# Kernel optimization log

Measured on AMD Instinct MI355X. Metric: run time of the kernel, lower is better.

Reference implementation:

```python
"""One inference step of a hybrid diffusion / flow-matching backbone (DEPTH layers).

Each layer runs two parallel token mixers on one adaLN-modulated RMS-normalised input:
  A) FNet Fourier mixing over 4 channel groups (real part of the orthonormal DFT over positions x group
     channels; latent positions are the 2-D grid rows x GRID_W columns), then a linear map;
  B) bidirectional Mamba-2 SSD with grouped B/C heads, centred depthwise conv on x/B/C, chunked scans
     (one per direction, separate dt / A parameters, summed), SiLU(z) gate and gated RMSNorm,
     then a branch projection.
The branches are merged with per-channel sigmoid gates and one output projection, followed by an
adaLN-modulated squared-ReLU MLP. Residuals are gated by the adaLN gates. One final RMSNorm.

Context tokens are an un-noised prefix: same weights, modulated by c_ctx, reading only context.
Latent SSD scans start from the cached final context scan state of the same direction.

Inputs:
  x_prompt        (BATCH, SEQ, D_MODEL)            context tokens of new requests
  x_sample        (DEC_BATCH, DEC_SEQ, D_MODEL)    noisy latent tokens (grid DEC_SEQ//GRID_W x GRID_W)
  state_ssm_fwd   (DEC_BATCH, DEPTH, N_HEADS, HEAD_DIM, D_STATE)  cached final forward context scan state
  state_ssm_bwd   (DEC_BATCH, DEPTH, N_HEADS, HEAD_DIM, D_STATE)  cached final backward context scan state
  c               (DEC_BATCH, D_MODEL)             conditioning vector of the latent requests
  c_ctx           (D_MODEL,)                       learned context modulation vector
  weights (stacked with leading DEPTH axis)
Output tuple:
  (y_prompt      (BATCH, SEQ, D_MODEL),
   y_sample      (DEC_BATCH, DEC_SEQ, D_MODEL),
   new_state_fwd (BATCH, DEPTH, N_HEADS, HEAD_DIM, D_STATE),
   new_state_bwd (BATCH, DEPTH, N_HEADS, HEAD_DIM, D_STATE))
"""
import jax, jax.numpy as jnp
from jax import lax
import numpy as np

D_MODEL = 1024
BATCH = 32
SEQ = 256
DEPTH = 1
DEC_BATCH = 2
DEC_SEQ = 2048

GRID_W = 64
F_GROUPS = 4
F_GROUP_W = D_MODEL // 4
F_WIDTH = F_GROUPS * F_GROUP_W
D_INNER = 2 * D_MODEL
HEAD_DIM = 64
N_HEADS = D_INNER // HEAD_DIM
N_BC_GROUPS = 4
HEADS_PER_GROUP = N_HEADS // N_BC_GROUPS
D_STATE = 128
CONV_W = 5
CHUNK = 128
D_FF = 4 * D_MODEL
N_BRANCH = 2
N_MOD = 6
D_XBC = D_INNER + 2 * N_BC_GROUPS * D_STATE
D_IN_PROJ = F_WIDTH + D_INNER + D_XBC + 2 * N_HEADS + N_BRANCH * D_MODEL
SPLITS = (F_WIDTH, F_WIDTH + D_INNER, F_WIDTH + D_INNER + D_XBC,
          F_WIDTH + D_INNER + D_XBC + 2 * N_HEADS)
EPS = 1e-6


def rmsnorm(x, g):
    xf = x.astype(jnp.float32)
    y = xf * lax.rsqrt(jnp.mean(xf * xf, axis=-1, keepdims=True) + EPS)
    return (y * g.astype(jnp.float32)).astype(x.dtype)


def dwconv_centred(u, w, b):
    y = lax.conv_general_dilated(
        u, w[:, None, :].astype(u.dtype), window_strides=(1,),
        padding=[(CONV_W // 2, CONV_W // 2)],
        dimension_numbers=('NWC', 'WIO', 'NWC'), feature_group_count=u.shape[-1])
    return y + b.astype(u.dtype)


def fourier_mix(u, grid):
    b, l, _ = u.shape
    uf = u.astype(jnp.float32).reshape(b, l, F_GROUPS, F_GROUP_W)
    if grid:
        rows = l // GRID_W
        uf = uf.reshape(b, rows, GRID_W, F_GROUPS, F_GROUP_W)
        y = jnp.fft.fftn(uf, axes=(1, 2, 4), norm="ortho").real
    else:
        y = jnp.fft.fftn(uf, axes=(1, 3), norm="ortho").real
    return y.reshape(b, l, F_WIDTH).astype(u.dtype)


def ssd_scan(xh, dt, A, Bm, Cm, h0):
    """Chunked Mamba-2 SSD. xh (b,l,H,P), dt (b,l,H), A (H,), Bm/Cm (b,l,G,N), h0 (b,H,P,N); float32."""
    b, l = xh.shape[:2]
    nc = l // CHUNK
    G, R = N_BC_GROUPS, HEADS_PER_GROUP
    x = xh.reshape(b, nc, CHUNK, G, R, HEAD_DIM)
    dtc = dt.reshape(b, nc, CHUNK, G, R)
    acum = jnp.cumsum(dtc * A.reshape(G, R), axis=2)
    xdt = x * dtc[..., None]
    Bc = Bm.reshape(b, nc, CHUNK, G, D_STATE)
    Cc = Cm.reshape(b, nc, CHUNK, G, D_STATE)
    seg = acum[:, :, :, None] - acum[:, :, None, :]
    lower = jnp.tril(jnp.ones((CHUNK, CHUNK), dtype=bool))[:, :, None, None]
    Lmat = jnp.exp(jnp.where(lower, seg, -jnp.inf))
    cb = jnp.einsum('bcign,bcjgn->bcijg', Cc, Bc)
    y_diag = jnp.einsum('bcijg,bcijgr,bcjgrp->bcigrp', cb, Lmat, xdt)
    decay = jnp.exp(acum[:, :, -1:] - acum)
    states = jnp.einsum('bcjgn,bcjgr,bcjgrp->bcgrpn', Bc, decay, xdt)
    chunk_decay = jnp.exp(acum[:, :, -1])

    def step(h, inp):
        s, dcy = inp
        return h * dcy[..., None, None] + s, h

    h0g = h0.reshape(b, G, R, HEAD_DIM, D_STATE)
    h_fin, h_enter = lax.scan(step, h0g, (jnp.moveaxis(states, 1, 0), jnp.moveaxis(chunk_decay, 1, 0)))
    h_enter = jnp.moveaxis(h_enter, 0, 1)
    y_off = jnp.einsum('bcign,bcgrpn,bcigr->bcigrp', Cc, h_enter, jnp.exp(acum))
    y = (y_diag + y_off).reshape(b, l, N_HEADS, HEAD_DIM)
    return y, h_fin.reshape(b, N_HEADS, HEAD_DIM, D_STATE)


def ssd_mixer(z, xbc, dt_raw, h_f0, h_b0, conv_w, conv_b, dt_bias, A_log, D_skip, norm_g):
    f32 = jnp.float32
    b, l, _ = xbc.shape
    xbc = jax.nn.silu(dwconv_centred(xbc, conv_w, conv_b))
    xs, Bm, Cm = jnp.split(xbc, [D_INNER, D_INNER + N_BC_GROUPS * D_STATE], axis=-1)
    xh = xs.astype(f32).reshape(b, l, N_HEADS, HEAD_DIM)
    Bm = Bm.astype(f32).reshape(b, l, N_BC_GROUPS, D_STATE)
    Cm = Cm.astype(f32).reshape(b, l, N_BC_GROUPS, D_STATE)
    dt = jax.nn.softplus(dt_raw.astype(f32).reshape(b, l, 2, N_HEADS) + dt_bias.astype(f32))
    A = -jnp.exp(A_log.astype(f32))
    y_f, h_f = ssd_scan(xh, dt[:, :, 0], A[0], Bm, Cm, h_f0.astype(f32))
    flip = lambda t: jnp.flip(t, axis=1)
    y_b, h_b = ssd_scan(flip(xh), flip(dt[:, :, 1]), A[1], flip(Bm), flip(Cm), h_b0.astype(f32))
    y = y_f + flip(y_b) + xh * D_skip.astype(f32)[:, None]
    y = y.reshape(b, l, D_INNER) * jax.nn.silu(z.astype(f32))
    return rmsnorm(y, norm_g).astype(z.dtype), h_f, h_b


def layer(x, mod, h_f0, h_b0, grid, norm1_g, w_in, w_fourier, conv_w, conv_b, dt_bias, A_log,
          D_skip, ssd_norm_g, w_ssd_out, w_out, norm2_g, w_ff1, w_ff2):
    shift1, scale1, gate1, shift2, scale2, gate2 = [mod[:, k][:, None] for k in range(N_MOD)]
    h = rmsnorm(x, norm1_g) * (1 + scale1) + shift1
    proj = h @ w_in
    u_f, z, xbc, dt_raw, gates = jnp.split(proj, list(SPLITS), axis=-1)
    y_f = fourier_mix(u_f, grid) @ w_fourier
    y_s, h_f, h_b = ssd_mixer(z, xbc, dt_raw, h_f0, h_b0, conv_w, conv_b, dt_bias, A_log,
                              D_skip, ssd_norm_g)
    y_s = y_s @ w_ssd_out
    g_f, g_s = jnp.split(jax.nn.sigmoid(gates), N_BRANCH, axis=-1)
    x = x + gate1 * ((g_f * y_f + g_s * y_s) @ w_out)
    h2 = rmsnorm(x, norm2_g) * (1 + scale2) + shift2
    x = x + gate2 * (jnp.square(jax.nn.relu(h2 @ w_ff1)) @ w_ff2)
    return x, h_f, h_b


def setup_inputs(seed: int = 0) -> dict:
    key = jax.random.key(seed)
    ks = jax.random.split(key, 32)
    f32 = jnp.float32
    nrm = lambda k, shape, s: jax.random.normal(k, shape, f32) * s
    dt0 = jnp.exp(jax.random.uniform(ks[10], (DEPTH, 2, N_HEADS), f32, np.log(1e-3), np.log(1e-1)))
    return {
        "x_prompt": nrm(ks[0], (BATCH, SEQ, D_MODEL), 1.0),
        "x_sample": nrm(ks[1], (DEC_BATCH, DEC_SEQ, D_MODEL), 1.0),
        "state_ssm_fwd": nrm(ks[2], (DEC_BATCH, DEPTH, N_HEADS, HEAD_DIM, D_STATE), 0.1),
        "state_ssm_bwd": nrm(ks[3], (DEC_BATCH, DEPTH, N_HEADS, HEAD_DIM, D_STATE), 0.1),
        "c": nrm(ks[4], (DEC_BATCH, D_MODEL), 1.0),
        "c_ctx": nrm(ks[5], (D_MODEL,), 1.0),
        "w_mod": nrm(ks[6], (DEPTH, D_MODEL, N_MOD * D_MODEL), D_MODEL ** -0.5),
        "b_mod": nrm(ks[7], (DEPTH, N_MOD * D_MODEL), 0.02),
        "norm1_g": 1.0 + nrm(ks[8], (DEPTH, D_MODEL), 0.02),
        "w_in": nrm(ks[9], (DEPTH, D_MODEL, D_IN_PROJ), D_MODEL ** -0.5),
        "w_fourier": nrm(ks[11], (DEPTH, F_WIDTH, D_MODEL), F_WIDTH ** -0.5),
        "conv_w": nrm(ks[12], (DEPTH, CONV_W, D_XBC), CONV_W ** -0.5),
        "conv_b": nrm(ks[13], (DEPTH, D_XBC), 0.02),
        "dt_bias": dt0 + jnp.log(-jnp.expm1(-dt0)),
        "A_log": jnp.log(jax.random.uniform(ks[14], (DEPTH, 2, N_HEADS), f32, 1.0, 16.0)),
        "D_skip": 1.0 + nrm(ks[15], (DEPTH, N_HEADS), 0.1),
        "ssd_norm_g": 1.0 + nrm(ks[16], (DEPTH, D_INNER), 0.02),
        "w_ssd_out": nrm(ks[17], (DEPTH, D_INNER, D_MODEL), D_INNER ** -0.5),
        "w_out": nrm(ks[18], (DEPTH, D_MODEL, D_MODEL), D_MODEL ** -0.5),
        "norm2_g": 1.0 + nrm(ks[19], (DEPTH, D_MODEL), 0.02),
        "w_ff1": nrm(ks[20], (DEPTH, D_MODEL, D_FF), D_MODEL ** -0.5),
        "w_ff2": nrm(ks[21], (DEPTH, D_FF, D_MODEL), D_FF ** -0.5),
        "final_norm_g": 1.0 + nrm(ks[22], (D_MODEL,), 0.02),
    }


def reference(x_prompt, x_sample, state_ssm_fwd, state_ssm_bwd, c, c_ctx, w_mod, b_mod, norm1_g,
              w_in, w_fourier, conv_w, conv_b, dt_bias, A_log, D_skip, ssd_norm_g, w_ssd_out,
              w_out, norm2_g, w_ff1, w_ff2, final_norm_g):
    bp = x_prompt.shape[0]
    xp, xs = x_prompt, x_sample
    zeros = jnp.zeros((bp, N_HEADS, HEAD_DIM, D_STATE), jnp.float32)
    new_f, new_b = [], []
    for i in range(DEPTH):
        mod_ctx = (jax.nn.silu(c_ctx)[None] @ w_mod[i] + b_mod[i]).reshape(1, N_MOD, D_MODEL)
        mod_lat = (jax.nn.silu(c) @ w_mod[i] + b_mod[i]).reshape(c.shape[0], N_MOD, D_MODEL)
        lw = (norm1_g[i], w_in[i], w_fourier[i], conv_w[i], conv_b[i], dt_bias[i], A_log[i],
              D_skip[i], ssd_norm_g[i], w_ssd_out[i], w_out[i], norm2_g[i], w_ff1[i], w_ff2[i])
        xp, hf, hb = layer(xp, mod_ctx, zeros, zeros, False, *lw)
        new_f.append(hf.astype(x_prompt.dtype))
        new_b.append(hb.astype(x_prompt.dtype))
        xs, _, _ = layer(xs, mod_lat, state_ssm_fwd[:, i], state_ssm_bwd[:, i], True, *lw)
    y_prompt = rmsnorm(xp, final_norm_g)
    y_sample = rmsnorm(xs, final_norm_g)
    new_state_fwd = jnp.stack(new_f, axis=1)
    new_state_bwd = jnp.stack(new_b, axis=1)
    return (y_prompt, y_sample, new_state_fwd, new_state_bwd)
```

## Files before the change

### kernel.hip

```cpp
#include <hip/hip_runtime.h>
#include <hip/hip_cooperative_groups.h>
#include <cstdio>
#include <cstdint>
namespace cg = cooperative_groups;

#ifndef PHMASK
#define PHMASK 0xFFFF
#endif
#define PH_ON(n) ((PHMASK >> (n)) & 1)
#ifndef REPEAT_PH
#define REPEAT_PH -1
#endif
#ifndef ONE_LAUNCH
#define ONE_LAUNCH 1
#endif

typedef unsigned short bf16_t;
typedef short bf16x8 __attribute__((ext_vector_type(8)));
typedef float f32x16 __attribute__((ext_vector_type(16)));

#define NT 512
constexpr int T = 12288, TP = 8192;
constexpr int NPH = 13;
constexpr size_t MiB = 1048576;
constexpr size_t WS_WF = 0, WS_WSO = 2 * MiB, WS_WO = 6 * MiB, WS_W1 = 8 * MiB, WS_W2 = 16 * MiB;
constexpr size_t WS_CSC = 24 * MiB, WS_A256 = 24 * MiB + 262144, WS_MOD = 24 * MiB + 524288, WS_DTB = 25 * MiB;
constexpr size_t WS_WIN = 28 * MiB;
constexpr size_t WS_YSB2 = 28 * MiB;
constexpr size_t WS_ZS = 45 * MiB;
constexpr size_t WS_XBC = 93 * MiB;
constexpr size_t WS_Z1P = 93 * MiB;
constexpr size_t WS_Z1S = 125 * MiB;
constexpr size_t WS_YFM = 141 * MiB;
constexpr size_t WS_YSSD = 93 * MiB;
constexpr size_t WS_XT = 165 * MiB;
constexpr size_t WS_CM = 213 * MiB, WS_BM = 225 * MiB, WS_BT = 237 * MiB;
constexpr size_t WS_M = 165 * MiB;
constexpr size_t WS_H2 = 189 * MiB;
constexpr size_t WS_F = 45 * MiB;
constexpr size_t WS_BAR = 249 * MiB;
constexpr size_t WS_END = 250 * MiB;
constexpr size_t DO_GATES = 0, DO_H1 = 48 * MiB, DO_UF = 72 * MiB, DO_APOS = 96 * MiB;
constexpr int LDS_ST = 147456;
constexpr int LDS_BYTES = 147472;

struct Params {
    const float* in[23];
    float* out;
    unsigned char* ws;
    int ph_lo, ph_hi;
};

__device__ __forceinline__ int tid_opaque() { int t = (int)__builtin_amdgcn_workitem_id_x(); asm volatile("" : "+v"(t)); return t; }
typedef __bf16 bf16x2v __attribute__((ext_vector_type(2)));
typedef float f32x2v __attribute__((ext_vector_type(2)));
__device__ __forceinline__ unsigned pk2(float lo, float hi) { f32x2v v = {lo, hi}; bf16x2v b = __builtin_convertvector(v, bf16x2v); return __builtin_bit_cast(unsigned, b); }
__device__ __forceinline__ bf16_t f2bf(float f) { return (bf16_t)(pk2(f, f) & 0xffffu); }
__device__ __forceinline__ float bf2f(bf16_t h) { return __uint_as_float(((unsigned)h) << 16); }
__device__ __forceinline__ float sigmf(float v) { return __builtin_amdgcn_rcpf(1.f + __expf(-v)); }
__device__ __forceinline__ float siluf(float v) { return v * sigmf(v); }
__device__ __forceinline__ int rowmap(int reg, int lane) { return (reg & 3) + 8 * (reg >> 2) + 4 * (lane >> 5); }


#define XB_TMO      128
#define XB_XCNT(j)  (256  + 64 * (j))
#define XB_XSUB(j)  (1280 + 64 * (j))
#define XB_XGEN(j)  (2304 + 64 * (j))
#define XB_TOP      3328
#define XB_TOPGEN   3392
#define XCD_BAR_WORDS 3456
#define XB_SPIN_CAP (1u << 18)
#define LAS __attribute__((address_space(3)))
__device__ __forceinline__ unsigned xb_ld(unsigned* p)              { return __hip_atomic_load(p, __ATOMIC_RELAXED, __HIP_MEMORY_SCOPE_AGENT); }
__device__ __forceinline__ unsigned xb_add(unsigned* p, unsigned v) { return __hip_atomic_fetch_add(p, v, __ATOMIC_RELAXED, __HIP_MEMORY_SCOPE_AGENT); }
__device__ __forceinline__ unsigned xb_xcc_id() { return (unsigned)__builtin_amdgcn_s_getreg((3 << 11) | 20) & 0xFu; }
#define XB_SPIN(cond, bar) do { unsigned _sp = 0; while (cond) { __builtin_amdgcn_s_sleep(1); \
    if ((++_sp & 255u) == 0u) { if (xb_ld(&(bar)[XB_TMO])) break; if (_sp > XB_SPIN_CAP) { atomicAdd(&(bar)[XB_TMO], 1u); break; } } } } while (0)
struct XcdBarrier { unsigned* bar; unsigned x; volatile LAS unsigned* st; };
__device__ __forceinline__ XcdBarrier xcd_barrier_post(unsigned* bar, volatile LAS unsigned* st) {
    XcdBarrier b; b.bar = bar; b.x = xb_xcc_id(); b.st = st;
    if (__builtin_amdgcn_workitem_id_x() == 0) (void)xb_add(&bar[XB_XCNT(b.x)], 1u);
    return b;
}
__device__ __forceinline__ void xcd_barrier_complete(unsigned* bar, unsigned x, unsigned& nloc, unsigned& nx) {
    const unsigned G = gridDim.x * gridDim.y * gridDim.z;
    unsigned sum, cnt, mine, sp = 0u;
    for (;;) {
        sum = 0u; cnt = 0u; mine = 0u;
#pragma unroll
        for (unsigned j = 0; j < 16; ++j) { const unsigned c = xb_ld(&bar[XB_XCNT(j)]); sum += c; cnt += (c > 0u) ? 1u : 0u; mine = (j == x) ? c : mine; }
        if (sum == G) break;
        __builtin_amdgcn_s_sleep(1);
        if ((++sp & 255u) == 0u) { if (xb_ld(&bar[XB_TMO])) break; if (sp > XB_SPIN_CAP) { atomicAdd(&bar[XB_TMO], 1u); break; } }
    }
    nloc = mine > 0u ? mine : 1u; nx = cnt > 0u ? cnt : 1u;
}
__device__ __forceinline__ void xcd_barrier(const XcdBarrier& b) {
    asm volatile("s_waitcnt vmcnt(0)" ::: "memory");
    __syncthreads();
    if (__builtin_amdgcn_workitem_id_x() == 0) {
        unsigned* bar = b.bar;
        __builtin_amdgcn_s_waitcnt(0);
        unsigned nloc = b.st[0], nx = b.st[1];
        if (nloc == 0u) { xcd_barrier_complete(bar, b.x, nloc, nx); b.st[0] = nloc; b.st[1] = nx; }
        const unsigned old = xb_add(&bar[XB_XSUB(b.x)], 1u);
        const unsigned gen = old / nloc;
        if (old + 1u == (gen + 1u) * nloc) {
            __builtin_amdgcn_fence(__ATOMIC_RELEASE, "agent");
            asm volatile("s_waitcnt vmcnt(0)" ::: "memory");
            const unsigned og = xb_add(&bar[XB_TOP], 1u);
            const unsigned tg = og / nx;
            if (og + 1u == (tg + 1u) * nx) xb_add(&bar[XB_TOPGEN], 1u);
            else XB_SPIN(xb_ld(&bar[XB_TOPGEN]) == tg, bar);
            __builtin_amdgcn_fence(__ATOMIC_ACQUIRE, "agent");
            xb_add(&bar[XB_XGEN(b.x)], 1u);
            asm volatile("s_waitcnt vmcnt(0)" ::: "memory");
        } else {
            XB_SPIN(xb_ld(&bar[XB_XGEN(b.x)]) == gen, bar);
            __builtin_amdgcn_fence(__ATOMIC_ACQUIRE, "agent");
            asm volatile("s_waitcnt vmcnt(0)" ::: "memory");
        }
    }
    __syncthreads();
}

template <int MI, int BK = 64, int NI = 2>
__device__ __forceinline__ void gemm_mainloop(f32x16 (&acc)[MI][NI], const bf16_t* __restrict__ A, int lda, const bf16_t* __restrict__ Bt, int ldb, int K, unsigned char* lds) {
    constexpr int BM = 128 * MI, BN = 64 * NI;
    constexpr int RS = (BK + 8) * 2;
    constexpr int VPR = BK / 8;
    constexpr int RPP = NT / VPR;
    constexpr int NA = BM / RPP, NB = BN / RPP;
    constexpr int ABYTES = BM * RS, BBYTES = BN * RS, STAGE = ABYTES + BBYTES;
    static_assert((NA == 2 || NA == 4) && (NB == 2 || NB == 4) && (NI == 2 || NI == 4), "tile config");
    const int tid = tid_opaque(), lane = tid & 63, wid = tid >> 6, wr = wid >> 1, wc = wid & 1;
    const int lr = tid / VPR, lk = tid % VPR;
    uint4 ra0, ra1, ra2, ra3, rb0, rb1, rb2, rb3;
    const bf16_t* Ap = A + (size_t)lr * lda + lk * 8;
    const bf16_t* Bp = Bt + (size_t)lr * ldb + lk * 8;
    const int nk = K / BK;
    const int wo = lr * RS + lk * 16;
#define G_LOAD(k0) { ra0 = *(const uint4*)(Ap + (k0)); ra1 = *(const uint4*)(Ap + (size_t)RPP * lda + (k0)); \
        if (NA == 4) { ra2 = *(const uint4*)(Ap + (size_t)(2 * RPP) * lda + (k0)); ra3 = *(const uint4*)(Ap + (size_t)(3 * RPP) * lda + (k0)); } \
        rb0 = *(const uint4*)(Bp + (k0)); rb1 = *(const uint4*)(Bp + (size_t)RPP * ldb + (k0)); \
        if (NB == 4) { rb2 = *(const uint4*)(Bp + (size_t)(2 * RPP) * ldb + (k0)); rb3 = *(const uint4*)(Bp + (size_t)(3 * RPP) * ldb + (k0)); } }
#define S_STORE(buf) { *(uint4*)((buf) + wo) = ra0; *(uint4*)((buf) + wo + RPP * RS) = ra1; \
        if (NA == 4) { *(uint4*)((buf) + wo + 2 * RPP * RS) = ra2; *(uint4*)((buf) + wo + 3 * RPP * RS) = ra3; } \
        *(uint4*)((buf) + ABYTES + wo) = rb0; *(uint4*)((buf) + ABYTES + wo + RPP * RS) = rb1; \
        if (NB == 4) { *(uint4*)((buf) + ABYTES + wo + 2 * RPP * RS) = rb2; *(uint4*)((buf) + ABYTES + wo + 3 * RPP * RS) = rb3; } }
    ra2 = ra3 = rb2 = rb3 = make_uint4(0, 0, 0, 0);
    __syncthreads();
    G_LOAD(0)
    S_STORE(lds)
    __syncthreads();
    const int aoff = (wr * 32 * MI + (lane & 31)) * RS + (lane >> 5) * 16;
    const int boff = ABYTES + (wc * 32 * NI + (lane & 31)) * RS + (lane >> 5) * 16;
#pragma unroll 1
    for (int kt = 0; kt < nk; ++kt) {
        unsigned char* cur = lds + (kt & 1) * STAGE;
        unsigned char* nxt = lds + ((kt + 1) & 1) * STAGE;
        const bool more = (kt + 1 < nk);
        if (more) { const int k0 = (kt + 1) * BK; G_LOAD(k0) }
#pragma unroll
        for (int ks = 0; ks < BK / 16; ++ks) {
            bf16x8 af0, af1, bf0, bf1, bf2, bf3;
            af0 = *(const bf16x8*)(cur + aoff + ks * 32);
            if (MI == 2) af1 = *(const bf16x8*)(cur + aoff + 32 * RS + ks * 32);
            bf0 = *(const bf16x8*)(cur + boff + ks * 32);
            bf1 = *(const bf16x8*)(cur + boff + 32 * RS + ks * 32);
            if (NI == 4) { bf2 = *(const bf16x8*)(cur + boff + 64 * RS + ks * 32); bf3 = *(const bf16x8*)(cur + boff + 96 * RS + ks * 32); }
            acc[0][0] = __builtin_amdgcn_mfma_f32_32x32x16_bf16(af0, bf0, acc[0][0], 0, 0, 0);
            acc[0][1] = __builtin_amdgcn_mfma_f32_32x32x16_bf16(af0, bf1, acc[0][1], 0, 0, 0);
            if (NI == 4) {
                acc[0][NI - 2] = __builtin_amdgcn_mfma_f32_32x32x16_bf16(af0, bf2, acc[0][NI - 2], 0, 0, 0);
                acc[0][NI - 1] = __builtin_amdgcn_mfma_f32_32x32x16_bf16(af0, bf3, acc[0][NI - 1], 0, 0, 0);
            }
            if (MI == 2) {
                acc[MI - 1][0] = __builtin_amdgcn_mfma_f32_32x32x16_bf16(af1, bf0, acc[MI - 1][0], 0, 0, 0);
                acc[MI - 1][1] = __builtin_amdgcn_mfma_f32_32x32x16_bf16(af1, bf1, acc[MI - 1][1], 0, 0, 0);
                if (NI == 4) {
                    acc[MI - 1][NI - 2] = __builtin_amdgcn_mfma_f32_32x32x16_bf16(af1, bf2, acc[MI - 1][NI - 2], 0, 0, 0);
                    acc[MI - 1][NI - 1] = __builtin_amdgcn_mfma_f32_32x32x16_bf16(af1, bf3, acc[MI - 1][NI - 1], 0, 0, 0);
                }
            }
        }
        if (more) S_STORE(nxt)
        __syncthreads();
    }
#undef G_LOAD
#undef S_STORE
}

template <int MI, int NI = 2>
__device__ __forceinline__ void zero_acc(f32x16 (&acc)[MI][NI]) {
#pragma unroll
    for (int mi = 0; mi < MI; ++mi)
#pragma unroll
        for (int ni = 0; ni < NI; ++ni)
#pragma unroll
            for (int r = 0; r < 16; ++r) acc[mi][ni][r] = 0.f;
}

template <int MI, int NI = 2, class F>
__device__ __forceinline__ void for_each_acc(f32x16 (&acc)[MI][NI], int row0, int col0, F f) {
    const int lane = tid_opaque() & 63, wid = tid_opaque() >> 6, wr = wid >> 1, wc = wid & 1;
#pragma unroll
    for (int mi = 0; mi < MI; ++mi)
#pragma unroll
        for (int ni = 0; ni < NI; ++ni) {
            const int col = col0 + wc * 32 * NI + ni * 32 + (lane & 31);
            const int rb = row0 + wr * 32 * MI + mi * 32 + 4 * (lane >> 5);
#pragma unroll
            for (int r = 0; r < 16; ++r) { float v = acc[mi][ni][r]; f(rb + (r & 3) + 8 * (r >> 2), col, v); acc[mi][ni][r] = v; }
        }
}

template <class F>
__device__ __forceinline__ void for_tiles(int n_mt, int n_nt, F f) {
    const int G = gridDim.x, b = blockIdx.x;
    const bool ok = ((G & 7) == 0) && ((n_mt & 7) == 0);
    const int xcd = ok ? (b & 7) : 0, mul = ok ? 8 : 1, mpx = ok ? (n_mt >> 3) : n_mt;
    const int t0 = ok ? (b >> 3) : b, tstep = ok ? (G >> 3) : G, ntot = mpx * n_nt;
#pragma unroll 1
    for (int t = t0; t < ntot; t += tstep) f(xcd + mul * (t % mpx), t / mpx);
}

__device__ __forceinline__ const float* xrow(const Params& p, int t) { return t < TP ? p.in[0] + (size_t)t * 1024 : p.in[1] + (size_t)(t - TP) * 1024; }
__device__ __forceinline__ int modidx(int t) { return t < TP ? 0 : 1 + ((t - TP) >> 11); }

__device__ __forceinline__ void phase_prep(const Params& p, unsigned char* lds) {
    const int tid = tid_opaque();
    float* mod = (float*)(p.ws + WS_MOD);
    constexpr int N_GEMV = 96, N_TR = 5136, N_ZERO = 1, N_TAB = 32 + 32 + 2048;
    constexpr int NITEMS = N_GEMV + N_TR + N_ZERO + N_TAB;
    for (int item = blockIdx.x; item < NITEMS; item += gridDim.x) {
        if (item < N_GEMV) {
            float* sv = (float*)lds;
            float* part = sv + 3072;
            __syncthreads();
            for (int i = tid; i < 3072; i += NT) { const int r = i >> 10, k = i & 1023; const float v = (r == 0) ? p.in[5][k] : p.in[4][(r - 1) * 1024 + k]; sv[i] = siluf(v); }
            __syncthreads();
            const int col = tid & 63, kq = tid >> 6, col0 = item * 64;
            const float* w = p.in[6] + (size_t)(kq * 128) * 6144 + col0 + col;
            float a0 = 0.f, a1 = 0.f, a2 = 0.f;
#pragma unroll 8
            for (int k = 0; k < 128; ++k) { const float wv = w[(size_t)k * 6144]; const int kk = kq * 128 + k; a0 += sv[kk] * wv; a1 += sv[1024 + kk] * wv; a2 += sv[2048 + kk] * wv; }
            part[(kq * 3 + 0) * 64 + col] = a0; part[(kq * 3 + 1) * 64 + col] = a1; part[(kq * 3 + 2) * 64 + col] = a2;
            __syncthreads();
            if (tid < 192) { const int r = tid >> 6, c = tid & 63; float s = p.in[7][col0 + c];
                for (int q = 0; q < 8; ++q) s += part[(q * 3 + r) * 64 + c];
                mod[r * 6144 + col0 + c] = s; }
        } else if (item < N_GEMV + N_TR) {
            int tI = item - N_GEMV; const float* src; bf16_t* dst; int K, N;
            if (tI < 2064) { src = p.in[9]; dst = (bf16_t*)(p.ws + WS_WIN); K = 1024; N = 8256; }
            else if (tI < 2320) { tI -= 2064; src = p.in[10]; dst = (bf16_t*)(p.ws + WS_WF); K = 1024; N = 1024; }
            else if (tI < 2832) { tI -= 2320; src = p.in[17]; dst = (bf16_t*)(p.ws + WS_WSO); K = 2048; N = 1024; }
            else if (tI < 3088) { tI -= 2832; src = p.in[18]; dst = (bf16_t*)(p.ws + WS_WO); K = 1024; N = 1024; }
            else if (tI < 4112) { tI -= 3088; src = p.in[20]; dst = (bf16_t*)(p.ws + WS_W1); K = 1024; N = 4096; }
            else { tI -= 4112; src = p.in[21]; dst = (bf16_t*)(p.ws + WS_W2); K = 4096; N = 1024; }
            const int nkt = K >> 6; const int k0 = (tI % nkt) * 64, n0 = (tI / nkt) * 64;
            bf16_t* ts = (bf16_t*)lds;
            __syncthreads();
#pragma unroll
            for (int i = 0; i < 2; ++i) { const int idx = tid + i * NT, kr = idx >> 4, nv = idx & 15;
                const float4 v = *(const float4*)(src + (size_t)(k0 + kr) * N + n0 + nv * 4);
                ts[(nv * 4 + 0) * 72 + kr] = f2bf(v.x); ts[(nv * 4 + 1) * 72 + kr] = f2bf(v.y); ts[(nv * 4 + 2) * 72 + kr] = f2bf(v.z); ts[(nv * 4 + 3) * 72 + kr] = f2bf(v.w); }
            __syncthreads();
            { const int n = tid >> 3, kv = tid & 7; *(uint4*)(dst + (size_t)(n0 + n) * K + k0 + kv * 8) = *(const uint4*)(ts + n * 72 + kv * 8); }
        } else if (item < N_GEMV + N_TR + N_ZERO) {
            uint4* d = (uint4*)(p.ws + WS_WIN + (size_t)8256 * 1024 * 2);
            for (int i = tid; i < 64 * 1024 * 2 / 16; i += NT) d[i] = make_uint4(0, 0, 0, 0);
        } else {
            const int tb = item - (N_GEMV + N_TR + N_ZERO);
            unsigned pk[4];
            bf16_t* dst; size_t e0;
            if (tb < 32) { dst = (bf16_t*)(p.ws + WS_CSC); e0 = (size_t)tb * 4096 + tid * 8;
#pragma unroll
                for (int j = 0; j < 8; j += 2) { float v[2];
                    for (int u = 0; u < 2; ++u) { const int e = (int)e0 + j + u, m = e >> 8, k = e & 255, cs = m >> 8, chp = m & 255; const float ang = (float)((chp * k) & 255) * (1.f / 128.f);
                        v[u] = (cs == 0 ? cospif(ang) : sinpif(ang)) * 0.0625f; }
                    pk[j >> 1] = pk2(v[0], v[1]); }
            } else if (tb < 64) { dst = (bf16_t*)(p.ws + WS_A256); e0 = (size_t)(tb - 32) * 4096 + tid * 8;
#pragma unroll
                for (int j = 0; j < 8; j += 2) { float v[2];
                    for (int u = 0; u < 2; ++u) { const int e = (int)e0 + j + u, lp = e >> 9, kk = e & 511, cs = kk >> 8, l = kk & 255; const float ang = (float)((lp * l) & 255) * (1.f / 128.f);
                        v[u] = (cs == 0 ? cospif(ang) : -sinpif(ang)) * 0.0625f; }
                    pk[j >> 1] = pk2(v[0], v[1]); }
            } else { dst = (bf16_t*)((unsigned char*)p.out + DO_APOS); e0 = (size_t)(tb - 64) * 4096 + tid * 8;
#pragma unroll
                for (int j = 0; j < 8; j += 2) { float v[2];
                    for (int u = 0; u < 2; ++u) { const int e = (int)e0 + j + u, lp = e >> 12, kk = e & 4095, cs = kk >> 11, l = kk & 2047;
                        const int r = l >> 6, c = l & 63, rp = lp >> 6, cp = lp & 63; const float ang = (float)((2 * r * rp + c * cp) & 63) * (1.f / 32.f);
                        v[u] = (cs == 0 ? cospif(ang) : -sinpif(ang)) * 0.02209708691f; }
                    pk[j >> 1] = pk2(v[0], v[1]); }
            }
            *(uint4*)(dst + e0) = make_uint4(pk[0], pk[1], pk[2], pk[3]);
        }
    }
}

__device__ __forceinline__ void phase_norm(const Params& p, int which) {
    const int lane = tid_opaque() & 63, wid = tid_opaque() >> 6;
    const float* mod = (const float*)(p.ws + WS_MOD);
    const float* g = which == 0 ? p.in[8] : (which == 1 ? p.in[19] : p.in[22]);
    bf16_t* dst = which == 0 ? (bf16_t*)((unsigned char*)p.out + DO_H1) : (bf16_t*)(p.ws + WS_H2);
    for (int t = blockIdx.x * 8 + wid; t < T; t += gridDim.x * 8) {
        const float* src = which == 0 ? xrow(p, t) : p.out + (size_t)t * 1024;
        float4 v[4]; float ss = 0.f;
#pragma unroll
        for (int i = 0; i < 4; ++i) { v[i] = *(const float4*)(src + i * 256 + lane * 4); ss += v[i].x * v[i].x + v[i].y * v[i].y + v[i].z * v[i].z + v[i].w * v[i].w; }
#pragma unroll
        for (int o = 32; o > 0; o >>= 1) ss += __shfl_xor(ss, o);
        const float rstd = rsqrtf(ss * (1.f / 1024.f) + 1e-6f);
        if (which == 2) {
#pragma unroll
            for (int i = 0; i < 4; ++i) { const int c = i * 256 + lane * 4; const float4 gg = *(const float4*)(g + c);
                float4 o; o.x = v[i].x * rstd * gg.x; o.y = v[i].y * rstd * gg.y; o.z = v[i].z * rstd * gg.z; o.w = v[i].w * rstd * gg.w;
                *(float4*)(p.out + (size_t)t * 1024 + c) = o; }
        } else {
            const float* mrow = mod + modidx(t) * 6144 + (which == 0 ? 0 : 3072);
#pragma unroll
            for (int i = 0; i < 4; ++i) { const int c = i * 256 + lane * 4; const float4 gg = *(const float4*)(g + c);
                const float4 sh = *(const float4*)(mrow + c), sc = *(const float4*)(mrow + 1024 + c);
                const float o0 = v[i].x * rstd * gg.x * (1.f + sc.x) + sh.x, o1 = v[i].y * rstd * gg.y * (1.f + sc.y) + sh.y;
                const float o2 = v[i].z * rstd * gg.z * (1.f + sc.z) + sh.z, o3 = v[i].w * rstd * gg.w * (1.f + sc.w) + sh.w;
                *(uint2*)(dst + (size_t)t * 1024 + c) = make_uint2(pk2(o0, o1), pk2(o2, o3)); }
        }
    }
}

__device__ __forceinline__ void phase_inproj(const Params& p, unsigned char* lds) {
    const bf16_t* h1 = (const bf16_t*)((unsigned char*)p.out + DO_H1);
    const bf16_t* W = (const bf16_t*)(p.ws + WS_WIN);
    bf16_t* uf = (bf16_t*)((unsigned char*)p.out + DO_UF);
    bf16_t* zs = (bf16_t*)(p.ws + WS_ZS);
    bf16_t* xbc = (bf16_t*)(p.ws + WS_XBC);
    float* dtb = (float*)(p.ws + WS_DTB);
    bf16_t* gates = (bf16_t*)((unsigned char*)p.out + DO_GATES);
    const float* dt_bias = p.in[13];
    auto epi = [&](const f32x16& a, int rb, int cb, int lane) {
        if (cb >= 8256) return;
        if (cb >= 6144 && cb < 6208) {
            const int j = cb - 6144 + (lane & 31); const float bias = dt_bias[j];
#pragma unroll
            for (int r = 0; r < 16; ++r) { const float x = a[r] + bias; dtb[(size_t)(rb + (r & 3) + 8 * (r >> 2)) * 64 + j] = x > 20.f ? x : log1pf(__expf(x)); }
        } else {
            bf16_t* dst; int ld, c0; bool sg = false;
            if (cb < 1024) { dst = uf; ld = 1024; c0 = cb; }
            else if (cb < 3072) { dst = zs; ld = 2048; c0 = cb - 1024; }
            else if (cb < 6144) { dst = xbc; ld = 3072; c0 = cb - 3072; }
            else { dst = gates; ld = 2048; c0 = cb - 6208; sg = true; }
            bf16_t* dp = dst + (size_t)rb * ld + c0 + (lane & 31);
            if (sg) {
#pragma unroll
                for (int r = 0; r < 16; ++r) dp[(size_t)((r & 3) + 8 * (r >> 2)) * ld] = f2bf(sigmf(a[r]));
            } else {
#pragma unroll
                for (int r = 0; r < 16; ++r) dp[(size_t)((r & 3) + 8 * (r >> 2)) * ld] = f2bf(a[r]);
// ... 360 lines not shown
        float wf[8], wb[8];
#pragma unroll
        for (int u = 0; u < 8; ++u) { wf[u] = __expf(sCumF[127] - sCumF[lv * 8 + u]) * sDtF[lv * 8 + u]; wb[u] = __expf(sCumB[0] - sCumB[lv * 8 + u]) * sDtB[lv * 8 + u]; }
#define XWF(w, a, b) pk2(__uint_as_float((w) << 16) * wf[a], __uint_as_float((w) & 0xffff0000u) * wf[b])
#define XWB(w, a, b) pk2(__uint_as_float((w) << 16) * wb[a], __uint_as_float((w) & 0xffff0000u) * wb[b])
        *(uint4*)(sXwF + soff) = make_uint4(XWF(rx0.x, 0, 1), XWF(rx0.y, 2, 3), XWF(rx0.z, 4, 5), XWF(rx0.w, 6, 7));
        *(uint4*)(sXwF + soff + 32 * 272) = make_uint4(XWF(rx1.x, 0, 1), XWF(rx1.y, 2, 3), XWF(rx1.z, 4, 5), XWF(rx1.w, 6, 7));
        *(uint4*)(sXwB + soff) = make_uint4(XWB(rx0.x, 0, 1), XWB(rx0.y, 2, 3), XWB(rx0.z, 4, 5), XWB(rx0.w, 6, 7));
        *(uint4*)(sXwB + soff + 32 * 272) = make_uint4(XWB(rx1.x, 0, 1), XWB(rx1.y, 2, 3), XWB(rx1.z, 4, 5), XWB(rx1.w, 6, 7));
#undef XWF
#undef XWB
    }
    f32x16 yo;
#pragma unroll
    for (int r = 0; r < 16; ++r) yo[r] = 0.f;
    if (BETA) {
        f32x16 cb0, cb1;
#pragma unroll
        for (int r = 0; r < 16; ++r) { cb0[r] = 0.f; cb1[r] = 0.f; }
#pragma unroll 2
        for (int ks = 0; ks < 8; ++ks) {
            const int ko = ks * 32 + lh * 16;
            const bf16x8 a = *(const bf16x8*)(sC + (wr * 32 + l31) * 272 + ko);
            const bf16x8 b0 = *(const bf16x8*)(sB + (wc * 64 + l31) * 272 + ko);
            const bf16x8 b1 = *(const bf16x8*)(sB + (wc * 64 + 32 + l31) * 272 + ko);
            const bf16x8 bh = *(const bf16x8*)(sH + (wc * 32 + l31) * 272 + ko);
            cb0 = __builtin_amdgcn_mfma_f32_32x32x16_bf16(a, b0, cb0, 0, 0, 0);
            cb1 = __builtin_amdgcn_mfma_f32_32x32x16_bf16(a, b1, cb1, 0, 0, 0);
            yo = __builtin_amdgcn_mfma_f32_32x32x16_bf16(a, bh, yo, 0, 0, 0);
        }
        {
            const int j0 = wc * 64 + l31, j1 = j0 + 32;
            const float fj0 = sCumF[j0], fj1 = sCumF[j1], bj0 = sCumB[j0], bj1 = sCumB[j1];
            const float df0 = sDtF[j0], df1 = sDtF[j1], db0 = sDtB[j0], db1 = sDtB[j1];
            const float* sCe = enterDir == 0 ? sCumF : sCumB;
#pragma unroll
            for (int r = 0; r < 16; ++r) {
                const int i = wr * 32 + rowmap(r, lane); const float fi = sCumF[i], bi = sCumB[i];
                const float e0 = j0 <= i ? __expf(fi - fj0) * df0 : 0.f, g0 = j0 >= i ? __expf(bi - bj0) * db0 : 0.f;
                const float e1 = j1 <= i ? __expf(fi - fj1) * df1 : 0.f, g1 = j1 >= i ? __expf(bi - bj1) * db1 : 0.f;
                float m0 = cb0[r] * (e0 + g0), m1 = cb1[r] * (e1 + g1);
                if (i == j0) m0 += Dh;
                if (i == j1) m1 += Dh;
                cb0[r] = m0; cb1[r] = m1;
                yo[r] *= __expf(sCe[i]);
            }
        }
        __syncthreads();
        {
            const int j0 = wc * 64 + l31;
#pragma unroll
            for (int r = 0; r < 16; ++r) { const int i = wr * 32 + rowmap(r, lane);
                *(bf16_t*)(sB + i * 272 + j0 * 2) = f2bf(cb0[r]); *(bf16_t*)(sB + i * 272 + (j0 + 32) * 2) = f2bf(cb1[r]); }
            if (ALPHA) { *(uint4*)(sC + soff) = rbt0; *(uint4*)(sC + soff + 32 * 272) = rbt1; *(uint4*)(sC + soff + 64 * 272) = rbt2; *(uint4*)(sC + soff + 96 * 272) = rbt3; }
        }
    }
    __syncthreads();
    if (ALPHA) {
        if (scaleB) {
#pragma unroll
            for (int r = 0; r < 16; ++r) accB[r] *= pB;
        }
    }
#pragma unroll 2
    for (int ks = 0; ks < 8; ++ks) {
        const int ko = ks * 32 + lh * 16;
        if (BETA) {
            const bf16x8 am = *(const bf16x8*)(sB + (wr * 32 + l31) * 272 + ko);
            const bf16x8 bx = *(const bf16x8*)(sX + (wc * 32 + l31) * 272 + ko);
            yo = __builtin_amdgcn_mfma_f32_32x32x16_bf16(am, bx, yo, 0, 0, 0);
        }
        if (ALPHA) {
            const bf16x8 bb = *(const bf16x8*)(sC + (wn * 32 + l31) * 272 + ko);
            const bf16x8 axf = *(const bf16x8*)(sXwF + (wp * 32 + l31) * 272 + ko);
            const bf16x8 axb = *(const bf16x8*)(sXwB + (wp * 32 + l31) * 272 + ko);
            accF = __builtin_amdgcn_mfma_f32_32x32x16_bf16(axf, bb, accF, 0, 0, 0);
            accB = __builtin_amdgcn_mfma_f32_32x32x16_bf16(axb, bb, accB, 0, 0, 0);
        }
    }
    if (BETA) {
        bf16_t* yp = yssd + (size_t)t0 * 2048 + h * 64 + wc * 32 + l31;
#pragma unroll
        for (int r = 0; r < 16; ++r) { const int i = wr * 32 + rowmap(r, lane); yp[(size_t)i * 2048] = f2bf(yo[r]); }
    }
    piF = pF;
    __syncthreads();
}

__device__ __forceinline__ void ssd_prompt_item(const Params& p, int seq, int h, unsigned char* lds) {
    const int lane = tid_opaque() & 63, wid = tid_opaque() >> 6, wp = wid >> 2, wn = wid & 3, l31 = lane & 31;
    const float AnegF = -__expf(p.in[14][h]), AnegB = -__expf(p.in[14][32 + h]), Dh = p.in[15][h];
    const int q0 = seq * 2;
    f32x16 SF1, SB, SF0, zero;
#pragma unroll
    for (int r = 0; r < 16; ++r) { SF1[r] = 0.f; SB[r] = 0.f; SF0[r] = 0.f; zero[r] = 0.f; }
    float piF1 = 1.f, piF0 = 1.f;
    ssd_cstep<true, false>(p, lds, q0 + 1, h, AnegF, AnegB, Dh, zero, 0, false, SF1, SB, piF1);
    ssd_cstep<true, true>(p, lds, q0, h, AnegF, AnegB, Dh, SB, 1, true, SF0, SB, piF0);
    {
        float* dstF = p.out + (size_t)T * 1024 + (size_t)(seq * 32 + h) * 8192;
        float* dstB = dstF + 8388608;
#pragma unroll
        for (int r = 0; r < 16; ++r) { const int o = (wp * 32 + rowmap(r, lane)) * 128 + wn * 32 + l31; dstF[o] = SF0[r] * piF1 + SF1[r]; dstB[o] = SB[r]; }
    }
    ssd_cstep<false, true>(p, lds, q0 + 1, h, AnegF, AnegB, Dh, SF0, 0, false, SF1, SB, piF0);
}

__device__ __forceinline__ void phase_ssd(const Params& p, unsigned char* lds) {
    const int G = gridDim.x, b = blockIdx.x;
    const bool bal = (G == 256);
    if (!bal || b < 128) {
#pragma unroll 1
        for (int v = b; v < 128; v += G) ssd_item(p, 32 + (v >> 6), v & 31, (v >> 5) & 1, lds);
    }
    const int p0 = bal ? (b < 128 ? 1024 : (b - 128) * 8) : b, pstep = bal ? 1 : G, pend = bal ? (b < 128 ? 1024 : (b - 128) * 8 + 8) : 1024;
#pragma unroll 1
    for (int pi = p0; pi < pend; pi += pstep) ssd_prompt_item(p, pi >> 5, pi & 31, lds);
}

__device__ __forceinline__ void phase_combine(const Params& p) {
    const int lane = tid_opaque() & 63, wid = tid_opaque() >> 6;
    bf16_t* yssd = (bf16_t*)(p.ws + WS_YSSD);
    const bf16_t* zs = (const bf16_t*)(p.ws + WS_ZS);
    const bf16_t* ysb2 = (const bf16_t*)(p.ws + WS_YSB2);
    const float* g = p.in[16];
    for (int t = blockIdx.x * 8 + wid; t < T; t += gridDim.x * 8) {
        float y[32]; float ss = 0.f;
#pragma unroll
        for (int i = 0; i < 4; ++i) { const int c = i * 512 + lane * 8;
            const uint4 a = *(const uint4*)(yssd + (size_t)t * 2048 + c), b = *(const uint4*)(zs + (size_t)t * 2048 + c);
            uint4 a2 = make_uint4(0u, 0u, 0u, 0u);
            if (t >= TP) a2 = *(const uint4*)(ysb2 + (size_t)(t - TP) * 2048 + c);
            const unsigned aw[4] = {a.x, a.y, a.z, a.w}, bw[4] = {b.x, b.y, b.z, b.w}, cw[4] = {a2.x, a2.y, a2.z, a2.w};
#pragma unroll
            for (int u = 0; u < 4; ++u) { const float y0 = (__uint_as_float(aw[u] << 16) + __uint_as_float(cw[u] << 16)) * siluf(__uint_as_float(bw[u] << 16)), y1 = (__uint_as_float(aw[u] & 0xffff0000u) + __uint_as_float(cw[u] & 0xffff0000u)) * siluf(__uint_as_float(bw[u] & 0xffff0000u));
                y[i * 8 + 2 * u] = y0; y[i * 8 + 2 * u + 1] = y1; ss += y0 * y0 + y1 * y1; } }
#pragma unroll
        for (int o = 32; o > 0; o >>= 1) ss += __shfl_xor(ss, o);
        const float rstd = rsqrtf(ss * (1.f / 2048.f) + 1e-6f);
#pragma unroll
        for (int i = 0; i < 4; ++i) { const int c = i * 512 + lane * 8; const float4 g0 = *(const float4*)(g + c), g1 = *(const float4*)(g + c + 4);
            *(uint4*)(yssd + (size_t)t * 2048 + c) = make_uint4(pk2(y[i * 8] * rstd * g0.x, y[i * 8 + 1] * rstd * g0.y), pk2(y[i * 8 + 2] * rstd * g0.z, y[i * 8 + 3] * rstd * g0.w),
                                                                pk2(y[i * 8 + 4] * rstd * g1.x, y[i * 8 + 5] * rstd * g1.y), pk2(y[i * 8 + 6] * rstd * g1.z, y[i * 8 + 7] * rstd * g1.w)); }
    }
}

__device__ __forceinline__ void phase_merge(const Params& p, unsigned char* lds) {
    const bf16_t* yfm = (const bf16_t*)(p.ws + WS_YFM);
    const bf16_t* ys = (const bf16_t*)(p.ws + WS_YSSD);
    const bf16_t* wf = (const bf16_t*)(p.ws + WS_WF);
    const bf16_t* wso = (const bf16_t*)(p.ws + WS_WSO);
    const bf16_t* gates = (const bf16_t*)((unsigned char*)p.out + DO_GATES);
    bf16_t* m = (bf16_t*)(p.ws + WS_M);
    for_tiles(96, 8, [&](int mt, int nt) {
        f32x16 acc[1][2], part[1][2]; zero_acc<1>(acc);
        gemm_mainloop<1, 128>(acc, yfm + (size_t)mt * 128 * 1024, 1024, wf + (size_t)nt * 128 * 1024, 1024, 1024, lds);
        for_each_acc<1>(acc, mt * 128, nt * 128, [&](int row, int col, float& v) { v *= bf2f(gates[(size_t)row * 2048 + col]); });
#pragma unroll
        for (int ni = 0; ni < 2; ++ni) part[0][ni] = acc[0][ni];
        zero_acc<1>(acc);
        gemm_mainloop<1, 128>(acc, ys + (size_t)mt * 128 * 2048, 2048, wso + (size_t)nt * 128 * 2048, 2048, 2048, lds);
        {
            const int lane = tid_opaque() & 63, wid = tid_opaque() >> 6, wr = wid >> 1, wc = wid & 1;
#pragma unroll
            for (int ni = 0; ni < 2; ++ni) { const int col = nt * 128 + wc * 64 + ni * 32 + (lane & 31); const int rb = mt * 128 + wr * 32 + 4 * (lane >> 5);
#pragma unroll
                for (int r = 0; r < 16; ++r) { const int row = rb + (r & 3) + 8 * (r >> 2);
                    const float v = part[0][ni][r] + acc[0][ni][r] * bf2f(gates[(size_t)row * 2048 + 1024 + col]);
                    m[(size_t)row * 1024 + col] = f2bf(v); } }
        }
    });
}

__device__ __forceinline__ void phase_out(const Params& p, unsigned char* lds) {
    const bf16_t* m = (const bf16_t*)(p.ws + WS_M);
    const bf16_t* wo = (const bf16_t*)(p.ws + WS_WO);
    const float* mod = (const float*)(p.ws + WS_MOD);
    for_tiles(96, 8, [&](int mt, int nt) {
        f32x16 acc[1][2]; zero_acc<1>(acc);
        gemm_mainloop<1, 128>(acc, m + (size_t)mt * 128 * 1024, 1024, wo + (size_t)nt * 128 * 1024, 1024, 1024, lds);
        for_each_acc<1>(acc, mt * 128, nt * 128, [&](int row, int col, float& v) {
            p.out[(size_t)row * 1024 + col] = xrow(p, row)[col] + mod[modidx(row) * 6144 + 2048 + col] * v; });
    });
}

__device__ __forceinline__ void phase_ff1(const Params& p, unsigned char* lds) {
    const bf16_t* h2 = (const bf16_t*)(p.ws + WS_H2);
    const bf16_t* w1 = (const bf16_t*)(p.ws + WS_W1);
    bf16_t* f = (bf16_t*)(p.ws + WS_F);
    for_tiles(48, 16, [&](int mt, int nt) {
        f32x16 acc[2][4]; zero_acc<2, 4>(acc);
        gemm_mainloop<2, 64, 4>(acc, h2 + (size_t)mt * 256 * 1024, 1024, w1 + (size_t)nt * 256 * 1024, 1024, 1024, lds);
        for_each_acc<2, 4>(acc, mt * 256, nt * 256, [&](int row, int col, float& v) { const float r = v > 0.f ? v : 0.f; f[(size_t)row * 4096 + col] = f2bf(r * r); });
    });
}

__device__ __forceinline__ void phase_ff2(const Params& p, unsigned char* lds) {
    const bf16_t* f = (const bf16_t*)(p.ws + WS_F);
    const bf16_t* w2 = (const bf16_t*)(p.ws + WS_W2);
    const float* mod = (const float*)(p.ws + WS_MOD);
    for_tiles(96, 8, [&](int mt, int nt) {
        f32x16 acc[1][2]; zero_acc<1>(acc);
        gemm_mainloop<1, 128>(acc, f + (size_t)mt * 128 * 4096, 4096, w2 + (size_t)nt * 128 * 4096, 4096, 4096, lds);
        for_each_acc<1>(acc, mt * 128, nt * 128, [&](int row, int col, float& v) {
            float* d = p.out + (size_t)row * 1024 + col; *d = *d + mod[modidx(row) * 6144 + 5120 + col] * v; });
    });
}

__global__ void __launch_bounds__(NT) fwd_megakernel(Params p) {
    extern __shared__ __attribute__((aligned(16))) unsigned char lds[];
    cg::grid_group grid = cg::this_grid();
    if (__builtin_amdgcn_workitem_id_x() == 0) *(uint4*)(lds + LDS_ST) = make_uint4(0u, 0u, 0u, 0u);
    __syncthreads();
    XcdBarrier xb = xcd_barrier_post((unsigned*)(p.ws + WS_BAR), (volatile LAS unsigned*)(lds + LDS_ST));
#define RUN(k, call) if (PH_ON(k) && p.ph_lo <= (k) && (k) < p.ph_hi) { call; } if ((k) == REPEAT_PH) { call; } if (p.ph_lo <= (k) && (k) + 1 < p.ph_hi) { if ((k) == 0) grid.sync(); else xcd_barrier(xb); }
    RUN(0, phase_prep(p, lds))
    RUN(1, phase_norm(p, 0))
    RUN(2, phase_inproj(p, lds))
    RUN(3, phase_conv_f1(p, lds))
    RUN(4, phase_f1(p, lds))
    RUN(5, phase_f2(p, lds))
    RUN(6, phase_ssd(p, lds))
    RUN(7, phase_combine(p))
    RUN(8, phase_merge(p, lds))
    RUN(9, phase_out(p, lds))
    RUN(10, phase_norm(p, 1))
    RUN(11, phase_ff1(p, lds))
    RUN(12, phase_ff2(p, lds))
    if (PH_ON(13) && p.ph_lo <= 13 && 13 < p.ph_hi) phase_norm(p, 2);
}

extern "C" void kernel_launch(void* const* d_in, const int* in_sizes, int n_in, void* d_out, int out_size, void* d_ws, size_t ws_size, hipStream_t stream) {
    static int grid_blocks = 0;
    if (grid_blocks == 0) {
        if (n_in != 23 || ws_size < WS_END || out_size != T * 1024 + 2 * 8388608) { fprintf(stderr, "kernel_launch: unexpected shapes (n_in %d, ws %zu, out %d)\n", n_in, ws_size, out_size); grid_blocks = -1; return; }
        int dev = 0, cus = 0, per_cu = 0;
        (void)hipGetDevice(&dev);
        (void)hipDeviceGetAttribute(&cus, hipDeviceAttributeMultiprocessorCount, dev);
        if (hipFuncSetAttribute((const void*)fwd_megakernel, hipFuncAttributeMaxDynamicSharedMemorySize, LDS_BYTES) != hipSuccess) { fprintf(stderr, "kernel_launch: hipFuncSetAttribute failed\n"); grid_blocks = -1; return; }
        if (hipOccupancyMaxActiveBlocksPerMultiprocessor(&per_cu, (const void*)fwd_megakernel, NT, LDS_BYTES) != hipSuccess || per_cu < 1) { fprintf(stderr, "kernel_launch: occupancy query failed (%d)\n", per_cu); grid_blocks = -1; return; }
        grid_blocks = cus * per_cu;
    }
    if (grid_blocks < 0) return;
    Params p{};
    for (int i = 0; i < 23; ++i) p.in[i] = (const float*)d_in[i];
    p.out = (float*)d_out; p.ws = (unsigned char*)d_ws;
    if (hipMemsetAsync((unsigned char*)d_ws + WS_BAR, 0, XCD_BAR_WORDS * 4, stream) != hipSuccess) { fprintf(stderr, "kernel_launch: memset failed\n"); return; }
#if ONE_LAUNCH
    p.ph_lo = 0; p.ph_hi = NPH + 1;
    void* args[] = {&p};
    hipError_t e = hipLaunchCooperativeKernel((const void*)fwd_megakernel, dim3(grid_blocks), dim3(NT), args, LDS_BYTES, stream);
    if (e != hipSuccess) fprintf(stderr, "cooperative launch failed: %s (grid %d)\n", hipGetErrorString(e), grid_blocks);
#else
    for (int ph = 0; ph <= NPH; ++ph) {
        p.ph_lo = ph; p.ph_hi = ph + 1;
        hipLaunchKernelGGL(fwd_megakernel, dim3(grid_blocks), dim3(NT), LDS_BYTES, stream, p);
    }
#endif
}
```

Baseline: 1.380 ms.

## Generalise GEMM warp layout and use 192x256 tiles for N=1024 GEMMs

The GEMM mainloop gains a configurable warp-row/column split and arbitrary MI/NI fragment counts. The merge, output and FF2 projections switch from 128x128 tiles (768 tiles) to 192x256 tiles (256 tiles), which raises arithmetic intensity and cuts redundant operand reloads. The merge phase also stops holding the first partial in registers. It writes the gated Fourier result to m in bf16 and then read-modify-writes it after the second GEMM. This adds an extra bf16 rounding and extra global traffic, and the larger per-thread accumulator set raises register pressure. Fewer tiles may also leave some CUs idle.

```diff
diff --git a/kernel.hip b/kernel.hip
--- a/kernel.hip
+++ b/kernel.hip
@@ -124,16 +124,17 @@
     __syncthreads();
 }
 
-template <int MI, int BK = 64, int NI = 2>
+template <int MI, int BK = 64, int NI = 2, int WR = 4>
 __device__ __forceinline__ void gemm_mainloop(f32x16 (&acc)[MI][NI], const bf16_t* __restrict__ A, int lda, const bf16_t* __restrict__ Bt, int ldb, int K, unsigned char* lds) {
-    constexpr int BM = 128 * MI, BN = 64 * NI;
+    constexpr int WC = 8 / WR;
+    constexpr int BM = 32 * MI * WR, BN = 32 * NI * WC;
     constexpr int RS = (BK + 8) * 2;
     constexpr int VPR = BK / 8;
     constexpr int RPP = NT / VPR;
     constexpr int NA = BM / RPP, NB = BN / RPP;
     constexpr int ABYTES = BM * RS, BBYTES = BN * RS, STAGE = ABYTES + BBYTES;
-    static_assert((NA == 2 || NA == 4) && (NB == 2 || NB == 4) && (NI == 2 || NI == 4), "tile config");
-    const int tid = tid_opaque(), lane = tid & 63, wid = tid >> 6, wr = wid >> 1, wc = wid & 1;
+    static_assert(NA >= 2 && NA <= 4 && NB >= 2 && NB <= 4 && BM % RPP == 0 && BN % RPP == 0, "tile config");
+    const int tid = tid_opaque(), lane = tid & 63, wid = tid >> 6, wr = wid / WC, wc = wid % WC;
     const int lr = tid / VPR, lk = tid % VPR;
     uint4 ra0, ra1, ra2, ra3, rb0, rb1, rb2, rb3;
     const bf16_t* Ap = A + (size_t)lr * lda + lk * 8;
@@ -141,13 +142,17 @@
     const int nk = K / BK;
     const int wo = lr * RS + lk * 16;
 #define G_LOAD(k0) { ra0 = *(const uint4*)(Ap + (k0)); ra1 = *(const uint4*)(Ap + (size_t)RPP * lda + (k0)); \
-        if (NA == 4) { ra2 = *(const uint4*)(Ap + (size_t)(2 * RPP) * lda + (k0)); ra3 = *(const uint4*)(Ap + (size_t)(3 * RPP) * lda + (k0)); } \
+        if (NA >= 3) ra2 = *(const uint4*)(Ap + (size_t)(2 * RPP) * lda + (k0)); \
+        if (NA >= 4) ra3 = *(const uint4*)(Ap + (size_t)(3 * RPP) * lda + (k0)); \
         rb0 = *(const uint4*)(Bp + (k0)); rb1 = *(const uint4*)(Bp + (size_t)RPP * ldb + (k0)); \
-        if (NB == 4) { rb2 = *(const uint4*)(Bp + (size_t)(2 * RPP) * ldb + (k0)); rb3 = *(const uint4*)(Bp + (size_t)(3 * RPP) * ldb + (k0)); } }
+        if (NB >= 3) rb2 = *(const uint4*)(Bp + (size_t)(2 * RPP) * ldb + (k0)); \
+        if (NB >= 4) rb3 = *(const uint4*)(Bp + (size_t)(3 * RPP) * ldb + (k0)); }
 #define S_STORE(buf) { *(uint4*)((buf) + wo) = ra0; *(uint4*)((buf) + wo + RPP * RS) = ra1; \
-        if (NA == 4) { *(uint4*)((buf) + wo + 2 * RPP * RS) = ra2; *(uint4*)((buf) + wo + 3 * RPP * RS) = ra3; } \
+        if (NA >= 3) *(uint4*)((buf) + wo + 2 * RPP * RS) = ra2; \
+        if (NA >= 4) *(uint4*)((buf) + wo + 3 * RPP * RS) = ra3; \
         *(uint4*)((buf) + ABYTES + wo) = rb0; *(uint4*)((buf) + ABYTES + wo + RPP * RS) = rb1; \
-        if (NB == 4) { *(uint4*)((buf) + ABYTES + wo + 2 * RPP * RS) = rb2; *(uint4*)((buf) + ABYTES + wo + 3 * RPP * RS) = rb3; } }
+        if (NB >= 3) *(uint4*)((buf) + ABYTES + wo + 2 * RPP * RS) = rb2; \
+        if (NB >= 4) *(uint4*)((buf) + ABYTES + wo + 3 * RPP * RS) = rb3; }
     ra2 = ra3 = rb2 = rb3 = make_uint4(0, 0, 0, 0);
     __syncthreads();
     G_LOAD(0)
@@ -163,26 +168,15 @@
         if (more) { const int k0 = (kt + 1) * BK; G_LOAD(k0) }
 #pragma unroll
         for (int ks = 0; ks < BK / 16; ++ks) {
-            bf16x8 af0, af1, bf0, bf1, bf2, bf3;
-            af0 = *(const bf16x8*)(cur + aoff + ks * 32);
-            if (MI == 2) af1 = *(const bf16x8*)(cur + aoff + 32 * RS + ks * 32);
-            bf0 = *(const bf16x8*)(cur + boff + ks * 32);
-            bf1 = *(const bf16x8*)(cur + boff + 32 * RS + ks * 32);
-            if (NI == 4) { bf2 = *(const bf16x8*)(cur + boff + 64 * RS + ks * 32); bf3 = *(const bf16x8*)(cur + boff + 96 * RS + ks * 32); }
-            acc[0][0] = __builtin_amdgcn_mfma_f32_32x32x16_bf16(af0, bf0, acc[0][0], 0, 0, 0);
-            acc[0][1] = __builtin_amdgcn_mfma_f32_32x32x16_bf16(af0, bf1, acc[0][1], 0, 0, 0);
-            if (NI == 4) {
-                acc[0][NI - 2] = __builtin_amdgcn_mfma_f32_32x32x16_bf16(af0, bf2, acc[0][NI - 2], 0, 0, 0);
-                acc[0][NI - 1] = __builtin_amdgcn_mfma_f32_32x32x16_bf16(af0, bf3, acc[0][NI - 1], 0, 0, 0);
-            }
-            if (MI == 2) {
-                acc[MI - 1][0] = __builtin_amdgcn_mfma_f32_32x32x16_bf16(af1, bf0, acc[MI - 1][0], 0, 0, 0);
-                acc[MI - 1][1] = __builtin_amdgcn_mfma_f32_32x32x16_bf16(af1, bf1, acc[MI - 1][1], 0, 0, 0);
-                if (NI == 4) {
-                    acc[MI - 1][NI - 2] = __builtin_amdgcn_mfma_f32_32x32x16_bf16(af1, bf2, acc[MI - 1][NI - 2], 0, 0, 0);
-                    acc[MI - 1][NI - 1] = __builtin_amdgcn_mfma_f32_32x32x16_bf16(af1, bf3, acc[MI - 1][NI - 1], 0, 0, 0);
-                }
-            }
+            bf16x8 af[MI], bfr[NI];
+#pragma unroll
+            for (int mi = 0; mi < MI; ++mi) af[mi] = *(const bf16x8*)(cur + aoff + mi * 32 * RS + ks * 32);
+#pragma unroll
+            for (int ni = 0; ni < NI; ++ni) bfr[ni] = *(const bf16x8*)(cur + boff + ni * 32 * RS + ks * 32);
+#pragma unroll
+            for (int mi = 0; mi < MI; ++mi)
+#pragma unroll
+                for (int ni = 0; ni < NI; ++ni) acc[mi][ni] = __builtin_amdgcn_mfma_f32_32x32x16_bf16(af[mi], bfr[ni], acc[mi][ni], 0, 0, 0);
         }
         if (more) S_STORE(nxt)
         __syncthreads();
@@ -201,9 +195,10 @@
             for (int r = 0; r < 16; ++r) acc[mi][ni][r] = 0.f;
 }
 
-template <int MI, int NI = 2, class F>
+template <int MI, int NI = 2, int WR = 4, class F>
 __device__ __forceinline__ void for_each_acc(f32x16 (&acc)[MI][NI], int row0, int col0, F f) {
-    const int lane = tid_opaque() & 63, wid = tid_opaque() >> 6, wr = wid >> 1, wc = wid & 1;
+    constexpr int WC = 8 / WR;
+    const int lane = tid_opaque() & 63, wid = tid_opaque() >> 6, wr = wid / WC, wc = wid % WC;
 #pragma unroll
     for (int mi = 0; mi < MI; ++mi)
 #pragma unroll
@@ -870,23 +865,14 @@
     const bf16_t* wso = (const bf16_t*)(p.ws + WS_WSO);
     const bf16_t* gates = (const bf16_t*)((unsigned char*)p.out + DO_GATES);
     bf16_t* m = (bf16_t*)(p.ws + WS_M);
-    for_tiles(96, 8, [&](int mt, int nt) {
-        f32x16 acc[1][2], part[1][2]; zero_acc<1>(acc);
-        gemm_mainloop<1, 128>(acc, yfm + (size_t)mt * 128 * 1024, 1024, wf + (size_t)nt * 128 * 1024, 1024, 1024, lds);
-        for_each_acc<1>(acc, mt * 128, nt * 128, [&](int row, int col, float& v) { v *= bf2f(gates[(size_t)row * 2048 + col]); });
-#pragma unroll
-        for (int ni = 0; ni < 2; ++ni) part[0][ni] = acc[0][ni];
-        zero_acc<1>(acc);
-        gemm_mainloop<1, 128>(acc, ys + (size_t)mt * 128 * 2048, 2048, wso + (size_t)nt * 128 * 2048, 2048, 2048, lds);
-        {
-            const int lane = tid_opaque() & 63, wid = tid_opaque() >> 6, wr = wid >> 1, wc = wid & 1;
-#pragma unroll
-            for (int ni = 0; ni < 2; ++ni) { const int col = nt * 128 + wc * 64 + ni * 32 + (lane & 31); const int rb = mt * 128 + wr * 32 + 4 * (lane >> 5);
-#pragma unroll
-                for (int r = 0; r < 16; ++r) { const int row = rb + (r & 3) + 8 * (r >> 2);
-                    const float v = part[0][ni][r] + acc[0][ni][r] * bf2f(gates[(size_t)row * 2048 + 1024 + col]);
-                    m[(size_t)row * 1024 + col] = f2bf(v); } }
-        }
+    for_tiles(64, 4, [&](int mt, int nt) {
+        f32x16 acc[3][2]; zero_acc<3, 2>(acc);
+        gemm_mainloop<3, 64, 2, 2>(acc, yfm + (size_t)mt * 192 * 1024, 1024, wf + (size_t)nt * 256 * 1024, 1024, 1024, lds);
+        for_each_acc<3, 2, 2>(acc, mt * 192, nt * 256, [&](int row, int col, float& v) { m[(size_t)row * 1024 + col] = f2bf(v * bf2f(gates[(size_t)row * 2048 + col])); });
+        zero_acc<3, 2>(acc);
+        gemm_mainloop<3, 64, 2, 2>(acc, ys + (size_t)mt * 192 * 2048, 2048, wso + (size_t)nt * 256 * 2048, 2048, 2048, lds);
+        for_each_acc<3, 2, 2>(acc, mt * 192, nt * 256, [&](int row, int col, float& v) {
+            bf16_t* d = m + (size_t)row * 1024 + col; *d = f2bf(bf2f(*d) + v * bf2f(gates[(size_t)row * 2048 + 1024 + col])); });
     });
 }
 
@@ -894,10 +880,10 @@
     const bf16_t* m = (const bf16_t*)(p.ws + WS_M);
     const bf16_t* wo = (const bf16_t*)(p.ws + WS_WO);
     const float* mod = (const float*)(p.ws + WS_MOD);
-    for_tiles(96, 8, [&](int mt, int nt) {
-        f32x16 acc[1][2]; zero_acc<1>(acc);
-        gemm_mainloop<1, 128>(acc, m + (size_t)mt * 128 * 1024, 1024, wo + (size_t)nt * 128 * 1024, 1024, 1024, lds);
-        for_each_acc<1>(acc, mt * 128, nt * 128, [&](int row, int col, float& v) {
+    for_tiles(64, 4, [&](int mt, int nt) {
+        f32x16 acc[3][2]; zero_acc<3, 2>(acc);
+        gemm_mainloop<3, 64, 2, 2>(acc, m + (size_t)mt * 192 * 1024, 1024, wo + (size_t)nt * 256 * 1024, 1024, 1024, lds);
+        for_each_acc<3, 2, 2>(acc, mt * 192, nt * 256, [&](int row, int col, float& v) {
             p.out[(size_t)row * 1024 + col] = xrow(p, row)[col] + mod[modidx(row) * 6144 + 2048 + col] * v; });
     });
 }
@@ -917,10 +903,10 @@
     const bf16_t* f = (const bf16_t*)(p.ws + WS_F);
     const bf16_t* w2 = (const bf16_t*)(p.ws + WS_W2);
     const float* mod = (const float*)(p.ws + WS_MOD);
-    for_tiles(96, 8, [&](int mt, int nt) {
-        f32x16 acc[1][2]; zero_acc<1>(acc);
-        gemm_mainloop<1, 128>(acc, f + (size_t)mt * 128 * 4096, 4096, w2 + (size_t)nt * 128 * 4096, 4096, 4096, lds);
-        for_each_acc<1>(acc, mt * 128, nt * 128, [&](int row, int col, float& v) {
+    for_tiles(64, 4, [&](int mt, int nt) {
+        f32x16 acc[3][2]; zero_acc<3, 2>(acc);
+        gemm_mainloop<3, 64, 2, 2>(acc, f + (size_t)mt * 192 * 4096, 4096, w2 + (size_t)nt * 256 * 4096, 4096, 4096, lds);
+        for_each_acc<3, 2, 2>(acc, mt * 192, nt * 256, [&](int row, int col, float& v) {
             float* d = p.out + (size_t)row * 1024 + col; *d = *d + mod[modidx(row) * 6144 + 5120 + col] * v; });
     });
 }
```

New measurement: 1.321 ms. 4.2% less time.
